# Optimization experiments

Measured on AMD Instinct MI355X. Metric: run time of the kernel, lower is better.

## Reference

```python
import math
import jax, jax.numpy as jnp
from jax import lax
import numpy as np

D_MODEL = 2048
BATCH = 32
SEQ = 256
DEPTH = 4
DEC_BATCH = 4
DEC_SEQ = 4096
PAST_LEN = 512

GRID_W = 64
POOL_GROUPS = 4
POOL_WIDTH = 1024
POOL_GROUP_DIM = POOL_WIDTH // POOL_GROUPS
POOL_WINDOWS = (2, 4, 8, 16)
DIFF_HEADS = 8
DIFF_QK_DIM = 64
DIFF_V_DIM = 128
DIFF_QK_WIDTH = DIFF_HEADS * 2 * DIFF_QK_DIM
DIFF_WIDTH = DIFF_HEADS * DIFF_V_DIM
NA_HEADS = 8
NA_HEAD_DIM = 128
NA_WIDTH = NA_HEADS * NA_HEAD_DIM
NA_WIN_R = 8
NA_WIN_C = 16
NA_KEY_COLS = 2 * NA_WIN_C
SGU_GROUPS = 4
SGU_WIDTH = 1024
SGU_CHUNK = 128
MIX_WIDTH = POOL_WIDTH + DIFF_WIDTH
EVEN_SPLITS = (POOL_WIDTH, POOL_WIDTH, DIFF_QK_WIDTH, DIFF_QK_WIDTH, DIFF_WIDTH, DIFF_WIDTH)
ODD_SPLITS = (NA_WIDTH, NA_WIDTH, NA_WIDTH, NA_WIDTH, SGU_WIDTH, SGU_WIDTH, SGU_WIDTH)
EVEN_IN = sum(EVEN_SPLITS)
ODD_IN = sum(ODD_SPLITS)
QUERY_BLOCK = 128
ROPE_BASE = 10000.0
ROPE_AXIS_DIM = DIFF_QK_DIM // 2
LN_EPS = 1e-5
NEG_INF = -1e30
DEEPNORM_ALPHA = (2 * DEPTH) ** 0.25
DEEPNORM_BETA = (8 * DEPTH) ** -0.25


def split_cols(x, sizes):
    idx = [int(i) for i in np.cumsum(sizes)[:-1]]
    return jnp.split(x, idx, axis=-1)


def layer_norm(x, g, b=None):
    xf = x.astype(jnp.float32)
    mu = jnp.mean(xf, -1, keepdims=True)
    var = jnp.mean(jnp.square(xf - mu), -1, keepdims=True)
    y = ((xf - mu) * lax.rsqrt(var + LN_EPS)).astype(x.dtype) * g
    return y if b is None else y + b


def rms_norm(x, g):
    xf = x.astype(jnp.float32)
    y = xf * lax.rsqrt(jnp.mean(jnp.square(xf), -1, keepdims=True) + LN_EPS)
    return y.astype(x.dtype) * g


def ada_params(cond, w_mod, b_mod):
    m = jax.nn.silu(cond) @ w_mod + b_mod
    return jnp.split(m, 3, axis=-1)


def _rotate(x, ang):
    cos = jnp.cos(ang).astype(x.dtype)
    sin = jnp.sin(ang).astype(x.dtype)
    x1, x2 = jnp.split(x, 2, axis=-1)
    return jnp.concatenate([x1 * cos - x2 * sin, x1 * sin + x2 * cos], axis=-1)


def rope_2d(x):
    L = x.shape[2]
    t = jnp.arange(L)
    row = (t // GRID_W).astype(jnp.float32)[:, None]
    col = (t % GRID_W).astype(jnp.float32)[:, None]
    inv = 1.0 / (ROPE_BASE ** (jnp.arange(0, ROPE_AXIS_DIM, 2, dtype=jnp.float32) / ROPE_AXIS_DIM))
    xr, xc = jnp.split(x, 2, axis=-1)
    return jnp.concatenate([_rotate(xr, row * inv), _rotate(xc, col * inv)], axis=-1)


def map_query_blocks(fn, *qs):
    b, h, L, _ = qs[0].shape
    nb = L // QUERY_BLOCK
    blocks = tuple(jnp.moveaxis(q.reshape(b, h, nb, QUERY_BLOCK, q.shape[-1]), 2, 0) for q in qs)
    out = lax.map(fn, blocks)
    return jnp.moveaxis(out, 0, 2).reshape(b, h, L, out.shape[-1])


def softmax_attention(q, k, v):
    scale = q.shape[-1] ** -0.5

    def block(qs):
        (qb,) = qs
        s = jnp.einsum('bhqd,bhkd->bhqk', qb, k).astype(jnp.float32) * scale
        p = jax.nn.softmax(s, axis=-1).astype(v.dtype)
        return jnp.einsum('bhqk,bhkd->bhqd', p, v)

    return map_query_blocks(block, q)


def diff_attention(q1, q2, k1, k2, v, lam):
    scale = DIFF_QK_DIM ** -0.5

    def block(qs):
        qb1, qb2 = qs
        s1 = jnp.einsum('bhqd,bhkd->bhqk', qb1, k1).astype(jnp.float32) * scale
        s2 = jnp.einsum('bhqd,bhkd->bhqk', qb2, k2).astype(jnp.float32) * scale
        p = jax.nn.softmax(s1, axis=-1) - lam * jax.nn.softmax(s2, axis=-1)
        return jnp.einsum('bhqk,bhkd->bhqd', p.astype(v.dtype), v)

    return map_query_blocks(block, q1, q2)


def _na_column_tables():
    ncb = GRID_W // NA_WIN_C
    blk = np.arange(ncb)
    qcol = blk[:, None] * NA_WIN_C + np.arange(NA_WIN_C)[None, :]
    kstart = np.clip(blk * NA_WIN_C - NA_WIN_C // 2, 0, GRID_W - NA_KEY_COLS)
    kcol = kstart[:, None] + np.arange(NA_KEY_COLS)[None, :]
    cstart = np.clip(qcol - NA_WIN_C // 2, 0, GRID_W - NA_WIN_C)
    valid = (kcol[:, None, :] >= cstart[:, :, None]) & (kcol[:, None, :] < cstart[:, :, None] + NA_WIN_C)
    dc = np.clip(kcol[:, None, :] - qcol[:, :, None] + NA_WIN_C - 1, 0, 2 * NA_WIN_C - 2)
    return kcol, valid, dc


def neighborhood_attention(q, k, v, ck, cv, rpb):
    B, H, L, d = q.shape
    rows = L // GRID_W
    win_r = min(NA_WIN_R, rows)
    ncb = GRID_W // NA_WIN_C
    kcol, valid, dc = _na_column_tables()
    nloc = win_r * NA_KEY_COLS
    kg = k.reshape(B, H, rows, GRID_W, d)
    vg = v.reshape(B, H, rows, GRID_W, v.shape[-1])
    qg = jnp.moveaxis(q.reshape(B, H, rows, ncb, NA_WIN_C, d), 2, 0)
    mask = jnp.asarray(np.broadcast_to(valid[:, :, None, :], (ncb, NA_WIN_C, win_r, NA_KEY_COLS)).reshape(ncb, NA_WIN_C, nloc))
    rpb_cols = rpb[:, :, dc]
    scale = d ** -0.5

    def row_step(args):
        r, qr = args
        rs = jnp.clip(r - win_r // 2, 0, rows - win_r)
        kr = lax.dynamic_slice_in_dim(kg, rs, win_r, axis=2)
        vr = lax.dynamic_slice_in_dim(vg, rs, win_r, axis=2)
        kb = jnp.moveaxis(kr[:, :, :, kcol, :], 2, 3).reshape(B, H, ncb, nloc, d)
        vb = jnp.moveaxis(vr[:, :, :, kcol, :], 2, 3).reshape(B, H, ncb, nloc, vr.shape[-1])
        dr = rs + jnp.arange(win_r) - r + NA_WIN_R - 1
        bias = jnp.transpose(rpb_cols[:, dr], (0, 2, 3, 1, 4)).reshape(H, ncb, NA_WIN_C, nloc)
        s_loc = jnp.einsum('bhnqd,bhnkd->bhnqk', qr, kb).astype(jnp.float32) * scale + bias.astype(jnp.float32)
        s_loc = jnp.where(mask, s_loc, NEG_INF)
        s_ctx = jnp.einsum('bhnqd,bhpd->bhnqp', qr, ck).astype(jnp.float32) * scale
        p = jax.nn.softmax(jnp.concatenate([s_loc, s_ctx], axis=-1), axis=-1).astype(v.dtype)
        return (jnp.einsum('bhnqk,bhnkd->bhnqd', p[..., :nloc], vb)
                + jnp.einsum('bhnqp,bhpd->bhnqd', p[..., nloc:], cv))

    out = lax.map(row_step, (jnp.arange(rows), qg))
    return jnp.moveaxis(out, 0, 2).reshape(B, H, L, out.shape[-1])


def multi_scale_pool(x, w_pool, pool_scale):
    B, L, C = x.shape
    xf = x.reshape(B, L, POOL_GROUPS, POOL_GROUP_DIM).astype(jnp.float32)
    cs = jnp.concatenate([jnp.zeros_like(xf[:, :1]), jnp.cumsum(xf, axis=1)], axis=1)
    t = jnp.arange(L)[:, None]
    half = jnp.asarray(POOL_WINDOWS)[None, :] // 2
    lo = jnp.clip(t - half, 0, L)
    hi = jnp.clip(t + half, 0, L)
    g = jnp.arange(POOL_GROUPS)[None, :]
    win_sum = cs[:, hi, g] - cs[:, lo, g]
    cnt = (hi - lo).astype(jnp.float32)[None, :, :, None]
    pooled = (win_sum / cnt - xf).astype(x.dtype)
    mixed = jnp.einsum('blgc,gcd->blgd', pooled, w_pool)
    return mixed.reshape(B, L, C) * pool_scale


def spatial_gating(u, v, ln_g, w_s, b_s):
    B, L, C = v.shape
    n = L // SGU_CHUNK
    vn = layer_norm(v, ln_g).reshape(B, n, SGU_CHUNK, SGU_GROUPS, C // SGU_GROUPS)
    s = jnp.einsum('gij,bnjgc->bnigc', w_s, vn) + jnp.transpose(b_s)[:, :, None]
    return u * s.reshape(B, L, C)


def even_branch(h, w_in, pool_w, pool_scale, diff_lam, diff_subln, layer_idx, ctx_k=None, ctx_v=None):
    B, L, _ = h.shape
    a_in, a_gate, q, k, v, b_gate = split_cols(h @ w_in, EVEN_SPLITS)
    ya = multi_scale_pool(a_in, pool_w, pool_scale) * jax.nn.silu(a_gate)
    q = q.reshape(B, L, DIFF_HEADS, 2, DIFF_QK_DIM).transpose(0, 2, 1, 3, 4)
    k = k.reshape(B, L, DIFF_HEADS, 2, DIFF_QK_DIM).transpose(0, 2, 1, 3, 4)
    v = v.reshape(B, L, DIFF_HEADS, DIFF_V_DIM).transpose(0, 2, 1, 3)
    q1, q2, k1, k2 = q[:, :, :, 0], q[:, :, :, 1], k[:, :, :, 0], k[:, :, :, 1]
    lam_init = 0.8 - 0.6 * math.exp(-0.3 * layer_idx)
    lam = (jnp.exp(jnp.sum(diff_lam[0] * diff_lam[1]).astype(jnp.float32))
           - jnp.exp(jnp.sum(diff_lam[2] * diff_lam[3]).astype(jnp.float32)) + lam_init)
    if ctx_k is None:
        new_k, new_v = jnp.concatenate([k1, k2], axis=-1), v
        kk1, kk2, vv = k1, k2, v
    else:
        new_k = new_v = None
        q1, q2 = rope_2d(q1), rope_2d(q2)
        kk1 = jnp.concatenate([rope_2d(k1), ctx_k[..., :DIFF_QK_DIM]], axis=2)
        kk2 = jnp.concatenate([rope_2d(k2), ctx_k[..., DIFF_QK_DIM:]], axis=2)
        vv = jnp.concatenate([v, ctx_v], axis=2)
    o = diff_attention(q1, q2, kk1, kk2, vv, lam)
    o = rms_norm(o, diff_subln) * (1.0 - lam_init)
    yb = o.transpose(0, 2, 1, 3).reshape(B, L, DIFF_WIDTH) * jax.nn.silu(b_gate)
    return jnp.concatenate([ya, yb], axis=-1), new_k, new_v


def odd_branch(h, w_in, rpb, sgu_ln, sgu_w, sgu_b, ctx_k=None, ctx_v=None):
    B, L, _ = h.shape
    q, k, v, c_gate, u, vs, d_gate = split_cols(h @ w_in, ODD_SPLITS)
    q, k, v = (t.reshape(B, L, NA_HEADS, NA_HEAD_DIM).transpose(0, 2, 1, 3) for t in (q, k, v))
    if ctx_k is None:
        new_k, new_v = k, v
        o = softmax_attention(q, k, v)
    else:
        new_k = new_v = None
        o = neighborhood_attention(q, k, v, ctx_k, ctx_v, rpb)
    yc = o.transpose(0, 2, 1, 3).reshape(B, L, NA_WIDTH) * jax.nn.silu(c_gate)
    yd = spatial_gating(u, vs, sgu_ln, sgu_w, sgu_b) * jax.nn.silu(d_gate)
    return jnp.concatenate([yc, yd], axis=-1), new_k, new_v


def setup_inputs(seed: int = 0) -> dict:
    key = jax.random.key(seed)
    ks = iter(jax.random.split(key, 64))

    def nrm(shape, s):
        return jax.random.normal(next(ks), shape, jnp.float32) * s

    d = {}
    d["x_prompt"] = nrm((BATCH, SEQ, D_MODEL), 1.0)
    d["x_sample"] = nrm((DEC_BATCH, DEC_SEQ, D_MODEL), 1.0)
    for l in range(DEPTH):
        if l % 2 == 0:
# ... rest of the reference not shown
```

## Files before the change

### kernel.hip

```cpp
#include <hip/hip_runtime.h>
#include <hip/hip_cooperative_groups.h>
#include <cstdio>
namespace cg = cooperative_groups;

#define DI __device__ __forceinline__
typedef unsigned short u16;
typedef unsigned int u32;
using bf16x8 = __attribute__((ext_vector_type(8))) short;
using f32x4 = __attribute__((ext_vector_type(4))) float;
using f32x16 = __attribute__((ext_vector_type(16))) float;
using u32x4 = __attribute__((ext_vector_type(4))) unsigned;
using u32x2 = __attribute__((ext_vector_type(2))) unsigned;
typedef __bf16 bf2_t __attribute__((ext_vector_type(2)));
typedef float f2_t __attribute__((ext_vector_type(2)));

#ifndef MULTI
#define MULTI 0
#endif
#ifndef REP0
#define REP0 1
#endif
#ifndef REP1
#define REP1 1
#endif
#ifndef ZERO_MASK
#define ZERO_MASK 0
#endif

constexpr int T_ALL = 24576, TP = 8192, DM = 2048;
constexpr float LOG2E = 1.4426950408889634f;
constexpr float ALPHA = 1.6817928305074290f;
constexpr float LN_EPS = 1e-5f;
constexpr int LDS_BYTES = 76288;
constexpr int NPHASE = 18;

constexpr size_t SZ_WIN_E = (size_t)6144 * 2048 * 2, SZ_WIN_O = (size_t)7168 * 2048 * 2;
constexpr size_t WS_WINT = 0;
constexpr size_t WS_WOUTT = WS_WINT + 2 * SZ_WIN_E + 2 * SZ_WIN_O;
constexpr size_t WS_POOLWT = WS_WOUTT + (size_t)4 * 2048 * 2048 * 2;
constexpr size_t WS_SGUW = WS_POOLWT + (size_t)2 * 4 * 256 * 256 * 2;
constexpr size_t WS_CK = WS_SGUW + (size_t)2 * 4 * 128 * 128 * 2;
constexpr size_t WS_CVT = WS_CK + (size_t)4 * 4194304;
constexpr size_t WS_MOD = WS_CVT + (size_t)4 * 4194304;
constexpr size_t WS_ROPE = WS_MOD + (size_t)4 * 5 * 6144 * 4;
constexpr size_t WS_H = WS_ROPE + 8192;
constexpr size_t WS_PROJ = WS_H + (size_t)T_ALL * 2048 * 2;
constexpr size_t WS_VT = WS_PROJ + (size_t)T_ALL * 7168 * 2;
constexpr size_t WS_END = WS_VT + (size_t)T_ALL * 1024 * 2;

struct Params {
  const float* in[52];
  float* out;
  unsigned char* ws;
  int ph_lo, ph_hi;
};

DI size_t ws_wint(int l) { return WS_WINT + (size_t)(l >> 1) * (SZ_WIN_E + SZ_WIN_O) + ((l & 1) ? SZ_WIN_E : 0); }

DI u32 pk2(float a, float b) { f2_t v = {a, b}; bf2_t r = __builtin_convertvector(v, bf2_t); return __builtin_bit_cast(u32, r); }
DI float bflo(u32 w) { return __uint_as_float(w << 16); }
DI float bfhi(u32 w) { return __uint_as_float(w & 0xffff0000u); }
DI float bf1(u16 w) { return __uint_as_float(((u32)w) << 16); }
DI float ex2(float x) { return __builtin_amdgcn_exp2f(x); }
DI float silu(float x) { return x / (1.f + __expf(-x)); }
DI f32x4 mfma16(bf16x8 a, bf16x8 b, f32x4 c) { return __builtin_amdgcn_mfma_f32_16x16x32_bf16(a, b, c, 0, 0, 0); }
DI f32x16 mfma32(bf16x8 a, bf16x8 b, f32x16 c) { return __builtin_amdgcn_mfma_f32_32x32x16_bf16(a, b, c, 0, 0, 0); }
DI bf16x8 ld8(const u16* p) { return *reinterpret_cast<const bf16x8*>(p); }
DI int opq(int x) { asm volatile("" : "+v"(x)); return x; }
#define TIDX opq((int)threadIdx.x)

DI void tr_tile(const float* __restrict__ src, size_t ld_src, u16* __restrict__ dst, size_t ld_dst, float* sT) {
  const int tid = TIDX;
  const int r = tid >> 4, c4 = (tid & 15) * 4;
#pragma unroll
  for (int i = 0; i < 4; ++i) {
    float4 v = *reinterpret_cast<const float4*>(src + (size_t)(r + 16 * i) * ld_src + c4);
    float* d = sT + (r + 16 * i) * 65 + c4;
    d[0] = v.x; d[1] = v.y; d[2] = v.z; d[3] = v.w;
  }
  __syncthreads();
  const int n = tid >> 2, ks = (tid & 3) * 16;
  u32 w[8];
#pragma unroll
  for (int j = 0; j < 8; ++j) w[j] = pk2(sT[(ks + 2 * j) * 65 + n], sT[(ks + 2 * j + 1) * 65 + n]);
  u32x4* o = reinterpret_cast<u32x4*>(dst + (size_t)n * ld_dst + ks);
  o[0] = u32x4{w[0], w[1], w[2], w[3]};
  o[1] = u32x4{w[4], w[5], w[6], w[7]};
  __syncthreads();
}

DI void cvt8(const float* __restrict__ src, u16* __restrict__ dst) {
  float4 a = *reinterpret_cast<const float4*>(src);
  float4 b = *reinterpret_cast<const float4*>(src + 4);
  *reinterpret_cast<u32x4*>(dst) = u32x4{pk2(a.x, a.y), pk2(a.z, a.w), pk2(b.x, b.y), pk2(b.z, b.w)};
}

DI void mod_item(const Params& p, int i, unsigned char* lds) {
  const int tid = TIDX;
  const int l = i / 96, n0 = (i % 96) * 64;
  float* sS = reinterpret_cast<float*>(lds);
  float* red = sS + 5 * 2048;
  const float* c = p.in[10];
  const float* cctx = p.in[11];
  for (int e = tid; e < 5 * 2048; e += 256) {
    int v = e >> 11, k = e & 2047;
    float x = (v == 0) ? cctx[k] : c[(v - 1) * 2048 + k];
    sS[e] = silu(x);
  }
  __syncthreads();
  const int kk = tid >> 4, c4 = (tid & 15) * 4;
  const float* W = p.in[12 + 10 * l] + n0 + c4;
  f32x4 acc[5];
#pragma unroll
  for (int v = 0; v < 5; ++v) acc[v] = f32x4{0.f, 0.f, 0.f, 0.f};
#pragma unroll 8
  for (int k = kk; k < 2048; k += 16) {
    float4 w = *reinterpret_cast<const float4*>(W + (size_t)k * 6144);
#pragma unroll
    for (int v = 0; v < 5; ++v) {
      float s = sS[v * 2048 + k];
      acc[v][0] += s * w.x; acc[v][1] += s * w.y; acc[v][2] += s * w.z; acc[v][3] += s * w.w;
    }
  }
#pragma unroll
  for (int v = 0; v < 5; ++v)
#pragma unroll
    for (int q = 0; q < 4; ++q) red[(kk * 5 + v) * 64 + c4 + q] = acc[v][q];
  __syncthreads();
  for (int t2 = tid; t2 < 320; t2 += 256) {
    int v = t2 >> 6, n = t2 & 63;
    float s = 0.f;
#pragma unroll
    for (int k2 = 0; k2 < 16; ++k2) s += red[(k2 * 5 + v) * 64 + n];
    float* mod = reinterpret_cast<float*>(p.ws + WS_MOD);
    mod[(size_t)(l * 5 + v) * 6144 + n0 + n] = s + p.in[13 + 10 * l][n0 + n];
  }
  __syncthreads();
}

DI void phase_prep(const Params& p, unsigned char* lds) {
  constexpr int N_MOD = 384, N_TRWIN = 13312, N_TRWOUT = 4096, N_TRPOOL = 128, N_SGU = 64, N_CK = 4096, N_CV = 2048;
  constexpr int TOTAL = N_MOD + N_TRWIN + N_TRWOUT + N_TRPOOL + N_SGU + N_CK + N_CV + 1;
  const int tid = TIDX;
  float* sT = reinterpret_cast<float*>(lds);
  for (int it = blockIdx.x; it < TOTAL; it += gridDim.x) {
    int i = it;
    if (i < N_MOD) { mod_item(p, i, lds); continue; }
    i -= N_MOD;
    if (i < N_TRWIN) {
      int l, base;
      if (i < 3072) { l = 0; base = 0; } else if (i < 6656) { l = 1; base = 3072; } else if (i < 9728) { l = 2; base = 6656; } else { l = 3; base = 9728; }
      i -= base;
      const int N = (l & 1) ? 7168 : 6144, nN = N / 64;
      const int kt = i / nN, nt = i % nN;
      tr_tile(p.in[14 + 10 * l] + (size_t)kt * 64 * N + nt * 64, N,
              reinterpret_cast<u16*>(p.ws + ws_wint(l)) + (size_t)nt * 64 * 2048 + kt * 64, 2048, sT);
      continue;
    }
    i -= N_TRWIN;
    if (i < N_TRWOUT) {
      const int l = i >> 10, r = i & 1023, kt = r >> 5, nt = r & 31;
      tr_tile(p.in[15 + 10 * l] + (size_t)kt * 64 * 2048 + nt * 64, 2048,
              reinterpret_cast<u16*>(p.ws + WS_WOUTT) + (size_t)l * 2048 * 2048 + (size_t)nt * 64 * 2048 + kt * 64, 2048, sT);
      continue;
    }
    i -= N_TRWOUT;
    if (i < N_TRPOOL) {
      const int e = i >> 6, r = i & 63, g = r >> 4, t = r & 15, kt = t >> 2, nt = t & 3;
      tr_tile(p.in[18 + 20 * e] + (size_t)g * 65536 + kt * 64 * 256 + nt * 64, 256,
              reinterpret_cast<u16*>(p.ws + WS_POOLWT) + (size_t)e * 262144 + g * 65536 + nt * 64 * 256 + kt * 64, 256, sT);
      continue;
    }
    i -= N_TRPOOL;
    if (i < N_SGU) {
      const int e = i >> 5, ch = i & 31;
      const size_t off = (size_t)ch * 2048 + tid * 8;
      cvt8(p.in[30 + 20 * e] + off, reinterpret_cast<u16*>(p.ws + WS_SGUW) + (size_t)e * 65536 + off);
      continue;
    }
    i -= N_SGU;
    if (i < N_CK) {
      const int l = i >> 10, ch = i & 1023;
      const size_t off = (size_t)ch * 2048 + tid * 8;
      cvt8(p.in[2 + 2 * l] + off, reinterpret_cast<u16*>(p.ws + WS_CK) + (size_t)l * 2097152 + off);
      continue;
    }
    i -= N_CK;
    if (i < N_CV) {
      const int l = i >> 9, r = i & 511, bh = r >> 4, t = r & 15, kt = t >> 1, nt = t & 1;
      tr_tile(p.in[3 + 2 * l] + (size_t)bh * 65536 + kt * 64 * 128 + nt * 64, 128,
              reinterpret_cast<u16*>(p.ws + WS_CVT) + (size_t)l * 2097152 + (size_t)bh * 65536 + nt * 64 * 512 + kt * 64, 512, sT);
      continue;
    }
    {
      float* rc = reinterpret_cast<float*>(p.ws + WS_ROPE);
      for (int e = tid; e < 1024; e += 256) {
        int pos = e >> 4, fi = e & 15;
        float inv = 1.0f / powf(10000.0f, (float)(2 * fi) / 32.0f);
        float ang = (float)pos * inv;
        rc[e] = cosf(ang);
        rc[1024 + e] = sinf(ang);
      }
    }
  }
}

DI void phase_mod0(const Params& p) {
  const int tid = TIDX;
  const float* mod = reinterpret_cast<const float*>(p.ws + WS_MOD);
  u16* H = reinterpret_cast<u16*>(p.ws + WS_H);
  for (int it = blockIdx.x; it < T_ALL / 4; it += gridDim.x) {
#pragma unroll
    for (int rr = 0; rr < 4; ++rr) {
      const int row = it * 4 + rr;
      const int cond = row < TP ? 0 : 1 + ((row - TP) >> 12);
      const float* src = row < TP ? p.in[0] + (size_t)row * 2048 : p.in[1] + (size_t)(row - TP) * 2048;
      const int e = tid * 8;
      const float* sh = mod + (size_t)cond * 6144 + e;
      float4 a = *reinterpret_cast<const float4*>(src + e), b = *reinterpret_cast<const float4*>(src + e + 4);
      float4 s0 = *reinterpret_cast<const float4*>(sh), s1 = *reinterpret_cast<const float4*>(sh + 4);
      float4 c0 = *reinterpret_cast<const float4*>(sh + 2048), c1 = *reinterpret_cast<const float4*>(sh + 2052);
      u32x4 o = {pk2(a.x * (1.f + c0.x) + s0.x, a.y * (1.f + c0.y) + s0.y), pk2(a.z * (1.f + c0.z) + s0.z, a.w * (1.f + c0.w) + s0.w),
                 pk2(b.x * (1.f + c1.x) + s1.x, b.y * (1.f + c1.y) + s1.y), pk2(b.z * (1.f + c1.z) + s1.z, b.w * (1.f + c1.w) + s1.w)};
      *reinterpret_cast<u32x4*>(H + (size_t)row * 2048 + e) = o;
    }
  }
}

enum { G_IN_EVEN = 0, G_IN_ODD = 1, G_OUT = 2 };

template <bool TR>
DI void gemm_tile(const u16* ga, const u16* gb, u16* sA, u16* sB, int tid, int wr, int wc, int fr, int fo0, int fo1, f32x4 (&acc)[4][4]) {
  constexpr int K = 2048;
#pragma unroll
  for (int a = 0; a < 4; ++a)
#pragma unroll
    for (int b = 0; b < 4; ++b) acc[a][b] = f32x4{0.f, 0.f, 0.f, 0.f};
#define GSTAGE(B_, KT_)                                                                                                   \
  _Pragma("unroll") for (int i = 0; i < 4; ++i) {                                                                         \
    __builtin_amdgcn_global_load_lds((const unsigned*)(ga + (size_t)i * 32 * K + (KT_) * 64),                             \
                                     (unsigned*)(sA + (B_) * 8192 + i * 2048 + tid * 8), 16, 0, 0);                       \
    __builtin_amdgcn_global_load_lds((const unsigned*)(gb + (size_t)i * 32 * K + (KT_) * 64),                             \
                                     (unsigned*)(sB + (B_) * 8192 + i * 2048 + tid * 8), 16, 0, 0);                       \
  }
  GSTAGE(0, 0)
  asm volatile("s_waitcnt vmcnt(0)" ::: "memory");
  __syncthreads();
  for (int kt = 0; kt < K / 64; ++kt) {
    const int buf = kt & 1;
    if (kt + 1 < K / 64) { GSTAGE(buf ^ 1, kt + 1) }
    const u16* cA = sA + buf * 8192 + (wr * 64 + fr) * 64;
    const u16* cB = sB + buf * 8192 + (wc * 64 + fr) * 64;
#pragma unroll
    for (int ks = 0; ks < 2; ++ks) {
      const int fo = ks ? fo1 : fo0;
      bf16x8 af[4], bfr[4];
#pragma unroll
      for (int m = 0; m < 4; ++m) af[m] = ld8(cA + m * 1024 + fo);
#pragma unroll
      for (int n = 0; n < 4; ++n) bfr[n] = ld8(cB + n * 1024 + fo);
#pragma unroll
      for (int m = 0; m < 4; ++m)
#pragma unroll
        for (int n = 0; n < 4; ++n) acc[m][n] = TR ? mfma16(bfr[n], af[m], acc[m][n]) : mfma16(af[m], bfr[n], acc[m][n]);
    }
    asm volatile("s_waitcnt vmcnt(0)" ::: "memory");
    __syncthreads();
  }
#undef GSTAGE
}

template <int MODE>
DI void gemm_phase(const Params& p, int l, unsigned char* lds) {
  constexpr int K = 2048;
  constexpr int N = (MODE == G_OUT) ? 2048 : (MODE == G_IN_EVEN ? 6144 : 7168);
  constexpr int NC = (MODE == G_IN_EVEN) ? 6144 : 7168;
  constexpr int nTn = N / 128;
  constexpr int TOTAL = nTn * 192;
  const u16* A = reinterpret_cast<const u16*>(p.ws + WS_H);
  const u16* Bt = (MODE == G_OUT) ? reinterpret_cast<const u16*>(p.ws + WS_WOUTT) + (size_t)l * 2048 * 2048
                                  : reinterpret_cast<const u16*>(p.ws + ws_wint(l));
  u16* sA = reinterpret_cast<u16*>(lds);
  u16* sB = sA + 2 * 128 * 64;
  const int tid = TIDX, lane = tid & 63, wid = tid >> 6;
  const int wr = wid >> 1, wc = wid & 1, fr = lane & 15, fq = lane >> 4;
  const int lrow = tid >> 3;
  const int csrc = ((tid & 7) ^ ((lrow >> 1) & 7)) * 8;
  const int swz = (fr >> 1) & 7;
  const int fo0 = (fq ^ swz) * 8, fo1 = ((4 + fq) ^ swz) * 8;
  u16* PROJ = reinterpret_cast<u16*>(p.ws + WS_PROJ);
  u16* VT = reinterpret_cast<u16*>(p.ws + WS_VT);
  const float* mod = reinterpret_cast<const float*>(p.ws + WS_MOD);
  const float* ropeC = reinterpret_cast<const float*>(p.ws + WS_ROPE);
  const float* ropeS = ropeC + 1024;

  for (int it = blockIdx.x; it < TOTAL; it += gridDim.x) {
    constexpr int PN = nTn / 8;
    const int rnd = it >> 9, vb = it & 511, q = rnd * 8 + (vb & 7), jj = vb >> 3;
    const int tm = (q / PN) * 8 + (jj & 7), tn = (q % PN) * 8 + (jj >> 3);
    const u16* ga = A + (size_t)(tm * 128 + lrow) * K + csrc;
    const u16* gb = Bt + (size_t)(tn * 128 + lrow) * K + csrc;
    f32x4 acc[4][4];
    const bool prompt = tm < 64;
    const int R0 = tm * 128 + wr * 64, C0 = tn * 128 + wc * 64;
    if (MODE == G_OUT) {
      gemm_tile<true>(ga, gb, sA, sB, tid, wr, wc, fr, fo0, fo1, acc);
      const int cond = prompt ? 0 : 1 + ((tm * 128 - TP) >> 12);
      const float* gate = mod + (size_t)(l * 5 + cond) * 6144 + 4096;
      float* X = p.out;
#pragma unroll
      for (int n = 0; n < 4; ++n) {
        const int col = C0 + n * 16 + 4 * fq;
        const float4 g4 = *reinterpret_cast<const float4*>(gate + col);
#pragma unroll
        for (int m = 0; m < 4; ++m) {
          const int row = R0 + m * 16 + fr;
          float4 xo;
          if (l == 0) xo = prompt ? *reinterpret_cast<const float4*>(p.in[0] + (size_t)row * 2048 + col)
                                  : *reinterpret_cast<const float4*>(p.in[1] + (size_t)(row - TP) * 2048 + col);
          else xo = *reinterpret_cast<const float4*>(X + (size_t)row * 2048 + col);
          float4 o;
          o.x = ALPHA * xo.x + g4.x * acc[m][n][0]; o.y = ALPHA * xo.y + g4.y * acc[m][n][1];
          o.z = ALPHA * xo.z + g4.z * acc[m][n][2]; o.w = ALPHA * xo.w + g4.w * acc[m][n][3];
          *reinterpret_cast<float4*>(X + (size_t)row * 2048 + col) = o;
        }
      }
    } else {
      const int sec = tn >> 3;
      const int SEC_Q = (MODE == G_IN_EVEN) ? 2 : 0, SEC_K = (MODE == G_IN_EVEN) ? 3 : 1, SEC_V = (MODE == G_IN_EVEN) ? 4 : 2;
      if (sec == SEC_V) {
        gemm_tile<false>(ga, gb, sA, sB, tid, wr, wc, fr, fo0, fo1, acc);
        const int rowb = R0 + fq * 4;
        const int hh = tn & 7;
        float* vout = p.out + (size_t)T_ALL * 2048 + (size_t)(2 * l + 1) * 8388608;
#pragma unroll
        for (int m = 0; m < 4; ++m) {
          const int row = rowb + m * 16;
#pragma unroll
          for (int n = 0; n < 4; ++n) {
            const int dv = wc * 64 + n * 16 + fr;
            u32x2 w = {pk2(acc[m][n][0], acc[m][n][1]), pk2(acc[m][n][2], acc[m][n][3])};
            if (prompt) {
              const int b = row >> 8, t = row & 255;
              *reinterpret_cast<u32x2*>(VT + ((size_t)((b * 8 + hh) * 128 + dv)) * 256 + t) = w;
#pragma unroll
              for (int j = 0; j < 4; ++j) vout[((size_t)((b * 8 + hh) * 256 + t + j)) * 128 + dv] = acc[m][n][j];
            } else {
              const int rs = row - TP, b = rs >> 12, t = rs & 4095;
              *reinterpret_cast<u32x2*>(VT + 8388608 + ((size_t)((b * 8 + hh) * 128 + dv)) * 4096 + t) = w;
            }
          }
// ... 287 lines not shown
  float pa = dl[lane] * dl[64 + lane], pb = dl[128 + lane] * dl[192 + lane];
#pragma unroll
  for (int o = 32; o >= 1; o >>= 1) { pa += __shfl_xor(pa, o); pb += __shfl_xor(pb, o); }
  const float lam_init = 0.8f - 0.6f * __expf(-0.3f * (float)l);
  const float lam = __expf(pa) - __expf(pb) + lam_init;

  u32 o1p[32];
  f32x16 O[4];
  float lsum;
#pragma unroll
  for (int comp = 0; comp < 2; ++comp) {
    AttnSrc s;
    if (sample) {
      s.k0 = reinterpret_cast<const u16*>(p.ws + WS_CK) + (size_t)l * 2097152 + (size_t)bh * 65536 + comp * 64; s.ks0 = 128;
      s.vt0 = reinterpret_cast<const u16*>(p.ws + WS_CVT) + (size_t)l * 2097152 + (size_t)bh * 65536; s.vs0 = 512; s.n0 = 8;
      s.k1 = PROJ + (size_t)seq0 * NC + 3072 + hd * 128 + comp * 64; s.ks1 = NC;
      s.vt1 = VT + 8388608 + (size_t)bh * 128 * 4096; s.vs1 = 4096; s.n1 = 64;
    } else {
      s.k0 = nullptr; s.vt0 = nullptr; s.ks0 = 0; s.vs0 = 0; s.n0 = 0;
      s.k1 = PROJ + (size_t)seq0 * NC + 3072 + hd * 128 + comp * 64; s.ks1 = NC;
      s.vt1 = VT + (size_t)bh * 128 * 256; s.vs1 = 256; s.n1 = 4;
    }
    const u16* qblk = PROJ + (size_t)(seq0 + qb * 128) * NC + 2048 + hd * 128 + comp * 64;
    attn_run<64, false>(s, qblk, NC, sQ, sK, sVT, O, lsum, 0, 0, 0, nullptr);
    const float inv = 1.f / lsum;
    if (comp == 0) {
#pragma unroll
      for (int d = 0; d < 4; ++d)
#pragma unroll
        for (int i = 0; i < 8; ++i) o1p[d * 8 + i] = pk2(O[d][2 * i] * inv, O[d][2 * i + 1] * inv);
    } else {
      float ssq = 0.f;
#pragma unroll
      for (int d = 0; d < 4; ++d)
#pragma unroll
        for (int i = 0; i < 8; ++i) {
          const u32 w = o1p[d * 8 + i];
          const float a = bflo(w) - lam * O[d][2 * i] * inv, c = bfhi(w) - lam * O[d][2 * i + 1] * inv;
          O[d][2 * i] = a; O[d][2 * i + 1] = c;
          ssq += a * a + c * c;
        }
      ssq += __shfl_xor(ssq, 32);
      const float rn = rsqrtf(ssq * (1.f / 128.f) + LN_EPS) * (1.f - lam_init);
      const float* subln = p.in[21 + 10 * l];
      const u16* gp = PROJ + (size_t)token * NC + 5120 + hd * 128;
      u16* yp = reinterpret_cast<u16*>(p.ws + WS_H) + (size_t)token * 2048 + 1024 + hd * 128;
#pragma unroll
      for (int d = 0; d < 4; ++d)
#pragma unroll
        for (int q = 0; q < 4; ++q) {
          const int dv = d * 32 + 8 * q + 4 * h;
          const u32x2 gw = *reinterpret_cast<const u32x2*>(gp + dv);
          const float4 sl = *reinterpret_cast<const float4*>(subln + dv);
          const float y0 = O[d][4 * q] * rn * sl.x * silu(bflo(gw[0]));
          const float y1 = O[d][4 * q + 1] * rn * sl.y * silu(bfhi(gw[0]));
          const float y2 = O[d][4 * q + 2] * rn * sl.z * silu(bflo(gw[1]));
          const float y3 = O[d][4 * q + 3] * rn * sl.w * silu(bfhi(gw[1]));
          *reinterpret_cast<u32x2*>(yp + dv) = (ZERO_MASK & 2) ? u32x2{0u, 0u} : u32x2{pk2(y0, y1), pk2(y2, y3)};
        }
    }
  }
}

DI void pool_item(const Params& p, int l, int pi, unsigned char* lds) {
  constexpr int NC = 6144;
  const int tid = TIDX, lane = tid & 63, wid = tid >> 6, fr = lane & 15, fq = lane >> 4;
  const int tb = pi >> 2, g = pi & 3, row0 = tb * 64;
  const int L = row0 < TP ? 256 : 4096;
  const int t0 = row0 < TP ? (row0 & 255) : ((row0 - TP) & 4095);
  u16* sIn = reinterpret_cast<u16*>(lds);
  u16* sP = sIn + 80 * 264;
  const u16* PROJ = reinterpret_cast<const u16*>(p.ws + WS_PROJ);
  __syncthreads();
#pragma unroll
  for (int i = 0; i < 10; ++i) {
    const int c = tid + 256 * i, rr = c >> 5, oc = c & 31;
    const int t = t0 - 8 + rr;
    u32x4 v = {0u, 0u, 0u, 0u};
    if (t >= 0 && t < L) v = *reinterpret_cast<const u32x4*>(PROJ + (size_t)(row0 - 8 + rr) * NC + g * 256 + oc * 8);
    *reinterpret_cast<u32x4*>(sIn + rr * 264 + oc * 8) = v;
  }
  __syncthreads();
  {
    const int oc = tid & 31, seg = tid >> 5;
    const int half = 1 << g;
#pragma unroll 1
    for (int tt = 0; tt < 8; ++tt) {
      const int tl = seg * 8 + tt, t = t0 + tl;
      const int lo = max(t - half, 0), hi = min(t + half, L);
      float a[8];
#pragma unroll
      for (int k = 0; k < 8; ++k) a[k] = 0.f;
      for (int s = lo; s < hi; ++s) {
        const u32x4 v = *reinterpret_cast<const u32x4*>(sIn + (s - t0 + 8) * 264 + oc * 8);
#pragma unroll
        for (int k = 0; k < 4; ++k) { a[2 * k] += bflo(v[k]); a[2 * k + 1] += bfhi(v[k]); }
      }
      const float ic = 1.f / (float)(hi - lo);
      const u32x4 x = *reinterpret_cast<const u32x4*>(sIn + (tl + 8) * 264 + oc * 8);
      u32x4 o;
#pragma unroll
      for (int k = 0; k < 4; ++k) o[k] = pk2(a[2 * k] * ic - bflo(x[k]), a[2 * k + 1] * ic - bfhi(x[k]));
      *reinterpret_cast<u32x4*>(sP + tl * 264 + oc * 8) = o;
    }
  }
  __syncthreads();
  const u16* W = reinterpret_cast<const u16*>(p.ws + WS_POOLWT) + (size_t)(l >> 1) * 262144 + (size_t)g * 65536;
  f32x4 acc[4][4];
#pragma unroll
  for (int a = 0; a < 4; ++a)
#pragma unroll
    for (int b = 0; b < 4; ++b) acc[a][b] = f32x4{0.f, 0.f, 0.f, 0.f};
#pragma unroll 2
  for (int ks = 0; ks < 8; ++ks) {
    bf16x8 af[4], bfr[4];
#pragma unroll
    for (int m = 0; m < 4; ++m) af[m] = ld8(sP + (m * 16 + fr) * 264 + ks * 32 + fq * 8);
#pragma unroll
    for (int n = 0; n < 4; ++n) bfr[n] = ld8(W + (size_t)(wid * 64 + n * 16 + fr) * 256 + ks * 32 + fq * 8);
#pragma unroll
    for (int m = 0; m < 4; ++m)
#pragma unroll
      for (int n = 0; n < 4; ++n) acc[m][n] = mfma16(bfr[n], af[m], acc[m][n]);
  }
  const float* pscale = p.in[19 + 10 * l];
  u16* Y = reinterpret_cast<u16*>(p.ws + WS_H);
#pragma unroll
  for (int n = 0; n < 4; ++n) {
    const int col = g * 256 + wid * 64 + n * 16 + 4 * fq;
    const float4 sc = *reinterpret_cast<const float4*>(pscale + col);
#pragma unroll
    for (int m = 0; m < 4; ++m) {
      const int row = row0 + m * 16 + fr;
      const u32x2 gw = *reinterpret_cast<const u32x2*>(PROJ + (size_t)row * NC + 1024 + col);
      float y0 = acc[m][n][0] * sc.x * silu(bflo(gw[0])), y1 = acc[m][n][1] * sc.y * silu(bfhi(gw[0]));
      float y2 = acc[m][n][2] * sc.z * silu(bflo(gw[1])), y3 = acc[m][n][3] * sc.w * silu(bfhi(gw[1]));
      if (ZERO_MASK & 1) { y0 = y1 = y2 = y3 = 0.f; }
      *reinterpret_cast<u32x2*>(Y + (size_t)row * 2048 + col) = u32x2{pk2(y0, y1), pk2(y2, y3)};
    }
  }
}

DI void phase_mix_even(const Params& p, int l, unsigned char* lds) {
#pragma unroll 1
  for (int it = blockIdx.x; it < 1024; it += gridDim.x) { int bh, qb; heavy_map(it, bh, qb); diff_item(p, l, true, bh, qb, lds); }
#pragma unroll 1
  for (int it = blockIdx.x; it < 512; it += gridDim.x) diff_item(p, l, false, it >> 1, it & 1, lds);
#pragma unroll 1
  for (int it = blockIdx.x; it < 1536; it += gridDim.x) pool_item(p, l, it, lds);
}

DI void na_item(const Params& p, int l, bool sample, int bh, int qb, unsigned char* lds) {
  constexpr int NC = 7168;
  const int tid = TIDX, lane = tid & 63, wid = tid >> 6, r = lane & 31, h = lane >> 5;
  const int b = bh >> 3, hd = bh & 7;
  u16* sQ = reinterpret_cast<u16*>(lds);
  u16* sK = sQ + 128 * 136;
  u16* sVT = sK + 64 * 136;
  float* sBias = reinterpret_cast<float*>(sVT + 128 * 72) + 64;
  const u16* PROJ = reinterpret_cast<const u16*>(p.ws + WS_PROJ);
  const u16* VT = reinterpret_cast<const u16*>(p.ws + WS_VT);
  const int seq0 = sample ? TP + b * 4096 : b * 256;
  const int token = seq0 + qb * 128 + wid * 32 + r;
  AttnSrc s;
  int qr = 0, qc = 0, rsmin = 0;
  f32x16 O[4];
  float lsum;
  const u16* qblk = PROJ + (size_t)(seq0 + qb * 128) * NC + hd * 128;
  if (sample) {
    __syncthreads();
    const float* rpb = p.in[18 + 10 * l] + hd * 465;
    for (int e = tid; e < 465; e += 256) sBias[e] = rpb[e] * LOG2E;
    const int r0 = qb * 2;
    qr = r0 + (wid >> 1); qc = (wid & 1) * 32 + r;
    rsmin = min(max(r0 - 4, 0), 56);
    const int rs1 = min(max(r0 - 3, 0), 56);
    s.k0 = reinterpret_cast<const u16*>(p.ws + WS_CK) + (size_t)l * 2097152 + (size_t)bh * 65536; s.ks0 = 128;
    s.vt0 = reinterpret_cast<const u16*>(p.ws + WS_CVT) + (size_t)l * 2097152 + (size_t)bh * 65536; s.vs0 = 512; s.n0 = 8;
    s.k1 = PROJ + (size_t)(seq0 + rsmin * 64) * NC + 1024 + hd * 128; s.ks1 = NC;
    s.vt1 = VT + 8388608 + (size_t)bh * 128 * 4096 + rsmin * 64; s.vs1 = 4096; s.n1 = rs1 + 8 - rsmin;
    attn_run<128, true>(s, qblk, NC, sQ, sK, sVT, O, lsum, qr, qc, rsmin, sBias);
  } else {
    s.k0 = nullptr; s.vt0 = nullptr; s.ks0 = 0; s.vs0 = 0; s.n0 = 0;
    s.k1 = PROJ + (size_t)seq0 * NC + 1024 + hd * 128; s.ks1 = NC;
    s.vt1 = VT + (size_t)bh * 128 * 256; s.vs1 = 256; s.n1 = 4;
    attn_run<128, false>(s, qblk, NC, sQ, sK, sVT, O, lsum, 0, 0, 0, nullptr);
  }
  const float inv = 1.f / lsum;
  const u16* gp = PROJ + (size_t)token * NC + 3072 + hd * 128;
  u16* yp = reinterpret_cast<u16*>(p.ws + WS_H) + (size_t)token * 2048 + hd * 128;
#pragma unroll
  for (int d = 0; d < 4; ++d)
#pragma unroll
    for (int q = 0; q < 4; ++q) {
      const int dv = d * 32 + 8 * q + 4 * h;
      const u32x2 gw = *reinterpret_cast<const u32x2*>(gp + dv);
      const float y0 = O[d][4 * q] * inv * silu(bflo(gw[0]));
      const float y1 = O[d][4 * q + 1] * inv * silu(bfhi(gw[0]));
      const float y2 = O[d][4 * q + 2] * inv * silu(bflo(gw[1]));
      const float y3 = O[d][4 * q + 3] * inv * silu(bfhi(gw[1]));
      *reinterpret_cast<u32x2*>(yp + dv) = (ZERO_MASK & 4) ? u32x2{0u, 0u} : u32x2{pk2(y0, y1), pk2(y2, y3)};
    }
}

DI void sgu_item(const Params& p, int l, int si, unsigned char* lds) {
  constexpr int NC = 7168;
  const int tid = TIDX, lane = tid & 63, wid = tid >> 6, fr = lane & 15, fq = lane >> 4;
  const int ch = si >> 2, g = si & 3, row0 = ch * 128;
  u16* vnT = reinterpret_cast<u16*>(lds);
  float* sMu = reinterpret_cast<float*>(vnT + 256 * 136);
  float* sRs = sMu + 128;
  const u16* PROJ = reinterpret_cast<const u16*>(p.ws + WS_PROJ);
  __syncthreads();
  {
    const int grp = tid >> 4, ln = tid & 15;
#pragma unroll 1
    for (int rr = 0; rr < 8; ++rr) {
      const u16* src = PROJ + (size_t)(row0 + grp * 8 + rr) * NC + 5120;
      float s = 0.f, ss = 0.f;
#pragma unroll
      for (int c8 = 0; c8 < 8; ++c8) {
        const u32x4 v = *reinterpret_cast<const u32x4*>(src + (ln + 16 * c8) * 8);
#pragma unroll
        for (int k = 0; k < 4; ++k) { const float a = bflo(v[k]), b = bfhi(v[k]); s += a + b; ss += a * a + b * b; }
      }
#pragma unroll
      for (int o = 8; o >= 1; o >>= 1) { s += __shfl_xor(s, o); ss += __shfl_xor(ss, o); }
      const float mu = s * (1.f / 1024.f);
      const float var = fmaxf(ss * (1.f / 1024.f) - mu * mu, 0.f);
      if (ln == 0) { sMu[grp * 8 + rr] = mu; sRs[grp * 8 + rr] = rsqrtf(var + LN_EPS); }
    }
  }
  __syncthreads();
  {
    const int j = tid & 127, hf = tid >> 7;
    const float mu = sMu[j], rs = sRs[j];
    const float* lng = p.in[19 + 10 * l] + g * 256;
    const u16* src = PROJ + (size_t)(row0 + j) * NC + 5120 + g * 256;
#pragma unroll 1
    for (int oc = hf * 16; oc < hf * 16 + 16; ++oc) {
      const u32x4 v = *reinterpret_cast<const u32x4*>(src + oc * 8);
      const float4 g0 = *reinterpret_cast<const float4*>(lng + oc * 8), g1 = *reinterpret_cast<const float4*>(lng + oc * 8 + 4);
      const float gg[8] = {g0.x, g0.y, g0.z, g0.w, g1.x, g1.y, g1.z, g1.w};
#pragma unroll
      for (int k = 0; k < 4; ++k) {
        const float a = (bflo(v[k]) - mu) * rs * gg[2 * k], b = (bfhi(v[k]) - mu) * rs * gg[2 * k + 1];
        const u32 w = pk2(a, b);
        vnT[(oc * 8 + 2 * k) * 136 + j] = (u16)(w & 0xffffu);
        vnT[(oc * 8 + 2 * k + 1) * 136 + j] = (u16)(w >> 16);
      }
    }
  }
  __syncthreads();
  const u16* W = reinterpret_cast<const u16*>(p.ws + WS_SGUW) + (size_t)(l >> 1) * 65536 + (size_t)g * 16384;
  const float* bs = p.in[21 + 10 * l] + g * 128;
  u16* Y = reinterpret_cast<u16*>(p.ws + WS_H);
#pragma unroll 1
  for (int ih = 0; ih < 2; ++ih) {
    f32x4 acc[4][4];
#pragma unroll
    for (int a = 0; a < 4; ++a)
#pragma unroll
      for (int b = 0; b < 4; ++b) acc[a][b] = f32x4{0.f, 0.f, 0.f, 0.f};
#pragma unroll
    for (int ks = 0; ks < 4; ++ks) {
      bf16x8 af[4], bfr[4];
#pragma unroll
      for (int m = 0; m < 4; ++m) af[m] = ld8(W + (size_t)(ih * 64 + m * 16 + fr) * 128 + ks * 32 + fq * 8);
#pragma unroll
      for (int n = 0; n < 4; ++n) bfr[n] = ld8(vnT + (wid * 64 + n * 16 + fr) * 136 + ks * 32 + fq * 8);
#pragma unroll
      for (int m = 0; m < 4; ++m)
#pragma unroll
        for (int n = 0; n < 4; ++n) acc[m][n] = mfma16(bfr[n], af[m], acc[m][n]);
    }
#pragma unroll
    for (int m = 0; m < 4; ++m) {
      const int ii = ih * 64 + m * 16 + fr;
      const float bias = bs[ii];
      const size_t rb = (size_t)(row0 + ii) * NC;
#pragma unroll
      for (int n = 0; n < 4; ++n) {
        const int c = g * 256 + wid * 64 + n * 16 + 4 * fq;
        const u32x2 uw = *reinterpret_cast<const u32x2*>(PROJ + rb + 4096 + c);
        const u32x2 dw = *reinterpret_cast<const u32x2*>(PROJ + rb + 6144 + c);
        float y0 = bflo(uw[0]) * (acc[m][n][0] + bias) * silu(bflo(dw[0])), y1 = bfhi(uw[0]) * (acc[m][n][1] + bias) * silu(bfhi(dw[0]));
        float y2 = bflo(uw[1]) * (acc[m][n][2] + bias) * silu(bflo(dw[1])), y3 = bfhi(uw[1]) * (acc[m][n][3] + bias) * silu(bfhi(dw[1]));
        if (ZERO_MASK & 8) { y0 = y1 = y2 = y3 = 0.f; }
        *reinterpret_cast<u32x2*>(Y + (size_t)(row0 + ii) * 2048 + 1024 + c) = u32x2{pk2(y0, y1), pk2(y2, y3)};
      }
    }
  }
}

DI void phase_mix_odd(const Params& p, int l, unsigned char* lds) {
#pragma unroll 1
  for (int it = blockIdx.x; it < 1024; it += gridDim.x) { int bh, qb; heavy_map(it, bh, qb); na_item(p, l, true, bh, qb, lds); }
#pragma unroll 1
  for (int it = blockIdx.x; it < 512; it += gridDim.x) na_item(p, l, false, it >> 1, it & 1, lds);
#pragma unroll 1
  for (int it = blockIdx.x; it < 768; it += gridDim.x) sgu_item(p, l, it, lds);
}

__global__ void __launch_bounds__(256, 2) fwd_megakernel(Params p) {
  extern __shared__ __attribute__((aligned(16))) unsigned char lds[];
  cg::grid_group grid = cg::this_grid();
  for (int ph = p.ph_lo; ph < p.ph_hi; ++ph) {
    if (ph == 0) phase_prep(p, lds);
    else if (ph == 1) phase_mod0(p);
    else {
      const int l = (ph - 2) >> 2, s = (ph - 2) & 3;
      if (s == 0) { for (int rep = 0; rep < REP0; ++rep) { if (l & 1) gemm_phase<G_IN_ODD>(p, l, lds); else gemm_phase<G_IN_EVEN>(p, l, lds); } }
      else if (s == 1) { for (int rep = 0; rep < REP1; ++rep) { if (l & 1) phase_mix_odd(p, l, lds); else phase_mix_even(p, l, lds); } }
      else if (s == 2) gemm_phase<G_OUT>(p, l, lds);
      else phase_ln(p, l);
    }
    if (ph + 1 < p.ph_hi) {
      grid.sync();
    }
  }
}

extern "C" void kernel_launch(void* const* d_in, const int* in_sizes, int n_in, void* d_out, int out_size, void* d_ws, size_t ws_size,
                              hipStream_t stream) {
  static int grid_blocks = 0;
  if (grid_blocks == 0) {
    if (n_in != 52 || ws_size < WS_END) {
      fprintf(stderr, "kernel_launch: expected 52 inputs and >= %zu bytes of workspace; got %d, %zu\n", (size_t)WS_END, n_in, ws_size);
      grid_blocks = -1;
      return;
    }
    int dev = 0, cus = 0, per_cu = 0;
    hipGetDevice(&dev);
    hipDeviceGetAttribute(&cus, hipDeviceAttributeMultiprocessorCount, dev);
    hipFuncSetAttribute((const void*)fwd_megakernel, hipFuncAttributeMaxDynamicSharedMemorySize, LDS_BYTES);
    hipOccupancyMaxActiveBlocksPerMultiprocessor(&per_cu, (const void*)fwd_megakernel, 256, LDS_BYTES);
    if (per_cu < 1) per_cu = 1;
    if (per_cu > 2) per_cu = 2;
    grid_blocks = cus * per_cu;
  }
  if (grid_blocks < 0) return;
  Params p{};
  for (int i = 0; i < 52; ++i) p.in[i] = (const float*)d_in[i];
  p.out = (float*)d_out;
  p.ws = (unsigned char*)d_ws;
#if MULTI
  for (int ph = 0; ph < NPHASE; ++ph) {
    p.ph_lo = ph; p.ph_hi = ph + 1;
    hipLaunchKernelGGL(fwd_megakernel, dim3(grid_blocks), dim3(256), LDS_BYTES, stream, p);
  }
#else
  p.ph_lo = 0; p.ph_hi = NPHASE;
  void* args[] = {&p};
  hipError_t e = hipLaunchCooperativeKernel((const void*)fwd_megakernel, dim3(grid_blocks), dim3(256), args, LDS_BYTES, stream);
  if (e != hipSuccess) fprintf(stderr, "cooperative launch failed: %s (grid %d)\n", hipGetErrorString(e), grid_blocks);
#endif
}
```

Before: 8.280 ms.

## Replace cooperative grid.sync with hierarchical per-XCD atomic barrier

Swaps the cooperative-groups grid-wide sync between megakernel phases for a custom two-level barrier. Blocks first arrive on a counter for their XCD, the last arriver on each XCD then syncs with the other XCDs through a top-level counter, and it releases local waiters via a per-XCD generation word. The aim is to cut the cost of the 17 grid barriers by keeping most spinning local to one XCD. In exchange it adds a memset before each launch, a timeout and escape path, and a dependence on the hardware XCC id register, which could break correctness if the fences are wrong.

```diff
diff --git a/kernel.hip b/kernel.hip
--- a/kernel.hip
+++ b/kernel.hip
@@ -46,7 +46,8 @@
 constexpr size_t WS_H = WS_ROPE + 8192;
 constexpr size_t WS_PROJ = WS_H + (size_t)T_ALL * 2048 * 2;
 constexpr size_t WS_VT = WS_PROJ + (size_t)T_ALL * 7168 * 2;
-constexpr size_t WS_END = WS_VT + (size_t)T_ALL * 1024 * 2;
+constexpr size_t WS_BAR = WS_VT + (size_t)T_ALL * 1024 * 2;
+constexpr size_t WS_END = WS_BAR + 16384;
 
 struct Params {
   const float* in[52];
@@ -940,9 +941,75 @@
   for (int it = blockIdx.x; it < 768; it += gridDim.x) sgu_item(p, l, it, lds);
 }
 
+#define XB_TMO      128
+#define XB_XCNT(j)  (256  + 64 * (j))
+#define XB_XSUB(j)  (1280 + 64 * (j))
+#define XB_XGEN(j)  (2304 + 64 * (j))
+#define XB_TOP      3328
+#define XB_TOPGEN   3392
+#define XCD_BAR_WORDS 3456
+#define XB_SPIN_CAP (1u << 18)
+#define LAS __attribute__((address_space(3)))
+DI unsigned xb_ld(unsigned* p)              { return __hip_atomic_load(p, __ATOMIC_RELAXED, __HIP_MEMORY_SCOPE_AGENT); }
+DI unsigned xb_add(unsigned* p, unsigned v) { return __hip_atomic_fetch_add(p, v, __ATOMIC_RELAXED, __HIP_MEMORY_SCOPE_AGENT); }
+DI unsigned xb_xcc_id() { return (unsigned)__builtin_amdgcn_s_getreg((3 << 11) | 20) & 0xFu; }
+#define XB_SPIN(cond, bar) do { unsigned _sp = 0; while (cond) { __builtin_amdgcn_s_sleep(1); \
+    if ((++_sp & 255u) == 0u) { if (xb_ld(&(bar)[XB_TMO])) break; if (_sp > XB_SPIN_CAP) { atomicAdd(&(bar)[XB_TMO], 1u); break; } } } } while (0)
+struct XcdBarrier { unsigned* bar; unsigned x; volatile LAS unsigned* st; };
+DI XcdBarrier xcd_barrier_post(unsigned* bar, volatile LAS unsigned* st) {
+  XcdBarrier b; b.bar = bar; b.x = xb_xcc_id(); b.st = st;
+  if (threadIdx.x == 0) (void)xb_add(&bar[XB_XCNT(b.x)], 1u);
+  return b;
+}
+DI void xcd_barrier_complete(unsigned* bar, unsigned x, unsigned& nloc, unsigned& nx) {
+  const unsigned G = gridDim.x * gridDim.y * gridDim.z;
+  unsigned sum, cnt, mine, sp = 0u;
+  for (;;) {
+    sum = 0u; cnt = 0u; mine = 0u;
+#pragma unroll
+    for (unsigned j = 0; j < 16; ++j) { const unsigned c = xb_ld(&bar[XB_XCNT(j)]); sum += c; cnt += (c > 0u) ? 1u : 0u; mine = (j == x) ? c : mine; }
+    if (sum == G) break;
+    __builtin_amdgcn_s_sleep(1);
+    if ((++sp & 255u) == 0u) { if (xb_ld(&bar[XB_TMO])) break; if (sp > XB_SPIN_CAP) { atomicAdd(&bar[XB_TMO], 1u); break; } }
+  }
+  nloc = mine > 0u ? mine : 1u; nx = cnt > 0u ? cnt : 1u;
+}
+DI void xcd_barrier(const XcdBarrier& b) {
+  asm volatile("s_waitcnt vmcnt(0)" ::: "memory");
+  __syncthreads();
+  if (threadIdx.x == 0) {
+    unsigned* bar = b.bar;
+    __builtin_amdgcn_s_waitcnt(0);
+    unsigned nloc = b.st[0], nx = b.st[1];
+    if (nloc == 0u) { xcd_barrier_complete(bar, b.x, nloc, nx); b.st[0] = nloc; b.st[1] = nx; }
+    const unsigned old = xb_add(&bar[XB_XSUB(b.x)], 1u);
+    const unsigned gen = old / nloc;
+    if (old + 1u == (gen + 1u) * nloc) {
+      __builtin_amdgcn_fence(__ATOMIC_RELEASE, "agent");
+      asm volatile("s_waitcnt vmcnt(0)" ::: "memory");
+      const unsigned og = xb_add(&bar[XB_TOP], 1u);
+      const unsigned tg = og / nx;
+      if (og + 1u == (tg + 1u) * nx) xb_add(&bar[XB_TOPGEN], 1u);
+      else XB_SPIN(xb_ld(&bar[XB_TOPGEN]) == tg, bar);
+      __builtin_amdgcn_fence(__ATOMIC_ACQUIRE, "agent");
+      xb_add(&bar[XB_XGEN(b.x)], 1u);
+      asm volatile("s_waitcnt vmcnt(0)" ::: "memory");
+    } else {
+      XB_SPIN(xb_ld(&bar[XB_XGEN(b.x)]) == gen, bar);
+      __builtin_amdgcn_fence(__ATOMIC_ACQUIRE, "agent");
+      asm volatile("s_waitcnt vmcnt(0)" ::: "memory");
+    }
+  }
+  __syncthreads();
+}
+
 __global__ void __launch_bounds__(256, 2) fwd_megakernel(Params p) {
   extern __shared__ __attribute__((aligned(16))) unsigned char lds[];
   cg::grid_group grid = cg::this_grid();
+  volatile LAS unsigned* xst = (volatile LAS unsigned*)(lds + LDS_BYTES - 16);
+  if (threadIdx.x == 0) { xst[0] = 0u; xst[1] = 0u; }
+  __syncthreads();
+  const XcdBarrier xb = xcd_barrier_post(reinterpret_cast<unsigned*>(p.ws + WS_BAR), xst);
   for (int ph = p.ph_lo; ph < p.ph_hi; ++ph) {
     if (ph == 0) phase_prep(p, lds);
     else if (ph == 1) phase_mod0(p);
@@ -954,7 +1021,8 @@
       else phase_ln(p, l);
     }
     if (ph + 1 < p.ph_hi) {
-      grid.sync();
+      if (ph == p.ph_lo) grid.sync();
+      else xcd_barrier(xb);
     }
   }
 }
@@ -989,6 +1057,7 @@
   }
 #else
   p.ph_lo = 0; p.ph_hi = NPHASE;
+  if (hipMemsetAsync((char*)d_ws + WS_BAR, 0, XCD_BAR_WORDS * 4, stream) != hipSuccess) { fprintf(stderr, "kernel_launch: memset of barrier words failed\n"); return; }
   void* args[] = {&p};
   hipError_t e = hipLaunchCooperativeKernel((const void*)fwd_megakernel, dim3(grid_blocks), dim3(256), args, LDS_BYTES, stream);
   if (e != hipSuccess) fprintf(stderr, "cooperative launch failed: %s (grid %d)\n", hipGetErrorString(e), grid_blocks);
```

Result: faster. 7.561 ms (-8.7%).
